# Performance work log

Measured on AMD Instinct MI355X. Metric: run time of the kernel, lower is better.

Reference implementation:

```python
"""One inference step of a hybrid streaming encoder trunk (DEPTH layers) for two request groups sharing weights.

Each layer: h = RMSNorm(x); ONE combined input projection h @ w_in whose columns are partitioned into
  [RWKV-7 group: r, k, v, decay-lora-in, iclr-lora-in, silu-gate z_a | short-conv group: B, C, xb, silu-gate z_b | merge gates g_a, g_b];
  branch A = RWKV-7 time mixing (token shift on its projected columns, data-dependent decay, vector-valued
  in-context learning rate, delta-rule state update, per-head GroupNorm + bonus), times silu(z_a), projected to D_MODEL;
  branch B = W_oB( B * silu(z_b) * causal_depthwise_conv3( C * xb ) );
  merge m = sigmoid(g_a) * out_a + sigmoid(g_b) * out_b; x += m @ w_out;
  per-layer input embedding: x += sigmoid(RMSNorm(x) @ w_ple_gate) * (p[i] @ w_ple).
Final RMSNorm.

Inputs:
  x_prompt (BATCH, SEQ, D_MODEL), x_sample (DEC_BATCH, DEC_SEQ, D_MODEL)
  state_wkv   (DEPTH, DEC_BATCH, N_HEADS_A, HEAD_DIM, HEAD_DIM)  RWKV-7 matrix state [value, key]
  state_shift (DEPTH, DEC_BATCH, SHIFT_COLS)  projected RWKV columns of the last frame (token-shift buffer)
  state_conv  (DEPTH, DEC_BATCH, CONV_W - 1, WIDTH_B)  last 2 gated conv-input rows
  p_prompt (DEPTH, BATCH, SEQ, PLE_DIM), p_sample (DEPTH, DEC_BATCH, DEC_SEQ, PLE_DIM)
  weights stacked with leading DEPTH axis.
Returns (y_prompt (BATCH, SEQ, D_MODEL), y_sample (DEC_BATCH, DEC_SEQ, D_MODEL),
  new_wkv_prompt (DEPTH, BATCH, N_HEADS_A, HEAD_DIM, HEAD_DIM), new_shift_prompt (DEPTH, BATCH, SHIFT_COLS),
  new_conv_prompt (DEPTH, BATCH, CONV_W - 1, WIDTH_B),
  new_wkv_sample (DEPTH, DEC_BATCH, N_HEADS_A, HEAD_DIM, HEAD_DIM), new_shift_sample (DEPTH, DEC_BATCH, SHIFT_COLS),
  new_conv_sample (DEPTH, DEC_BATCH, CONV_W - 1, WIDTH_B)).
"""
import math
import jax, jax.numpy as jnp
from jax import lax

D_MODEL = 1024
BATCH = 8
SEQ = 4096
DEPTH = 1
DEC_BATCH = 8
DEC_SEQ = 16

HEAD_DIM = 64
N_HEADS_A = D_MODEL // HEAD_DIM
WIDTH_A = N_HEADS_A * HEAD_DIM
DECAY_LORA = 64
ICLR_LORA = 64
WIDTH_B = D_MODEL
CONV_W = 3
PLE_DIM = 256
EPS = 1e-6
GN_EPS = 64e-5
DECAY_SCALE = math.exp(-0.5)
SHIFT_COLS = 3 * WIDTH_A + DECAY_LORA + ICLR_LORA + WIDTH_A
CONV_COLS = 4 * WIDTH_B
GATE_COLS = 2 * D_MODEL
IN_COLS = SHIFT_COLS + CONV_COLS + GATE_COLS


def rmsnorm(x, g):
    xf = x.astype(jnp.float32)
    y = xf * lax.rsqrt(jnp.mean(xf * xf, axis=-1, keepdims=True) + EPS)
    return (y * g.astype(jnp.float32)).astype(x.dtype)


def wkv7_scan(S0, r, w, kh, a, v, kt):
    """Per-token RWKV-7 recurrence. inputs (B,T,H,N) float32, S0 (B,H,N,N) as [value, key].
    S_t = S_{t-1} (diag(w_t) - kh_t^T (a_t*kh_t)) + v_t^T kt_t ;  y_t = S_t r_t."""
    def step(S, inp):
        r_t, w_t, kh_t, a_t, v_t, kt_t = inp
        sa = jnp.einsum('bhvk,bhk->bhv', S, kh_t)
        S = (S * w_t[:, :, None, :]
             - sa[..., None] * (a_t * kh_t)[:, :, None, :]
             + v_t[..., None] * kt_t[:, :, None, :])
        y_t = jnp.einsum('bhvk,bhk->bhv', S, r_t)
        return S, y_t
    xs = (jnp.moveaxis(r, 1, 0), jnp.moveaxis(w, 1, 0), jnp.moveaxis(kh, 1, 0),
          jnp.moveaxis(a, 1, 0), jnp.moveaxis(v, 1, 0), jnp.moveaxis(kt, 1, 0))
    S, ys = lax.scan(step, S0, xs)
    return jnp.moveaxis(ys, 0, 1), S


def hybrid_layer(x, p, wkv0, shift0, conv0, g_norm, w_in, mu_shift, w_decay0, w_decay2,
                 w_iclr0, w_iclr2, k_removal, k_replace, r_bonus, gn_w, gn_b, conv_w,
                 w_o_a, w_o_b, w_out, g_ple, w_ple_gate, w_ple):
    B_, T, _ = x.shape
    f32 = jnp.float32
    h = rmsnorm(x, g_norm)
    proj = h @ w_in
    pa = proj[..., :SHIFT_COLS]
    pb = proj[..., SHIFT_COLS:SHIFT_COLS + CONV_COLS]
    pg = proj[..., SHIFT_COLS + CONV_COLS:]

    pa_prev = jnp.concatenate([shift0[:, None, :].astype(pa.dtype), pa[:, :-1]], axis=1)
    pa_mix = pa + mu_shift * (pa_prev - pa)
    new_shift = pa[:, -1]
    r, k, v, w_lr, a_lr, z_a = jnp.split(
        pa_mix, [WIDTH_A, 2 * WIDTH_A, 3 * WIDTH_A, 3 * WIDTH_A + DECAY_LORA,
                 3 * WIDTH_A + DECAY_LORA + ICLR_LORA], axis=-1)
    r, k, v = r.astype(f32), k.astype(f32), v.astype(f32)
    d = w_decay0.astype(f32) + jnp.tanh(w_lr.astype(f32)) @ w_decay2.astype(f32)
    w = jnp.exp(-DECAY_SCALE * jax.nn.sigmoid(d))
    a = jax.nn.sigmoid(w_iclr0.astype(f32) + a_lr.astype(f32) @ w_iclr2.astype(f32))
    kappa = k * k_removal.astype(f32)
    kt = k * (1.0 + (a - 1.0) * k_replace.astype(f32))
    hs = (B_, T, N_HEADS_A, HEAD_DIM)
    r_h, w_h, a_h, v_h, kt_h = (t.reshape(hs) for t in (r, w, a, v, kt))
    kap_h = kappa.reshape(hs)
    kh_h = kap_h / jnp.maximum(jnp.linalg.norm(kap_h, axis=-1, keepdims=True), 1e-12)
    y, S = wkv7_scan(wkv0.astype(f32), r_h, w_h, kh_h, a_h, v_h, kt_h)
    mu = jnp.mean(y, axis=-1, keepdims=True)
    var = jnp.mean(jnp.square(y - mu), axis=-1, keepdims=True)
    yn = ((y - mu) * lax.rsqrt(var + GN_EPS)).reshape(B_, T, WIDTH_A)
    yn = yn * gn_w.astype(f32) + gn_b.astype(f32)
    bonus = jnp.sum(r_h * kt_h * r_bonus.astype(f32), axis=-1, keepdims=True) * v_h
    o_a = (yn + bonus.reshape(B_, T, WIDTH_A)).astype(x.dtype) * jax.nn.silu(z_a)
    out_a = o_a @ w_o_a

    gb, gc, xb, z_b = jnp.split(pb, 4, axis=-1)
    u = gc * xb
    u_pad = jnp.concatenate([conv0.astype(u.dtype), u], axis=1)
    cv = sum(conv_w[j] * u_pad[:, j:j + T] for j in range(CONV_W))
    new_conv = u_pad[:, -(CONV_W - 1):]
    out_b = (gb * cv * jax.nn.silu(z_b)) @ w_o_b

    g_a, g_b = jnp.split(jax.nn.sigmoid(pg), 2, axis=-1)
    x = x + (g_a * out_a + g_b * out_b) @ w_out

    x = x + jax.nn.sigmoid(rmsnorm(x, g_ple) @ w_ple_gate) * (p @ w_ple)
    return x, S.astype(x.dtype), new_shift, new_conv


def setup_inputs(seed: int = 0) -> dict:
    key = jax.random.key(seed)
    ks = jax.random.split(key, 32)
    nrm = lambda k, s, sc=1.0: jax.random.normal(k, s, jnp.float32) * sc
    L = DEPTH
    return {
        "x_prompt": nrm(ks[0], (BATCH, SEQ, D_MODEL)),
        "x_sample": nrm(ks[1], (DEC_BATCH, DEC_SEQ, D_MODEL)),
        "state_wkv": nrm(ks[2], (L, DEC_BATCH, N_HEADS_A, HEAD_DIM, HEAD_DIM), 0.5),
        "state_shift": nrm(ks[3], (L, DEC_BATCH, SHIFT_COLS)),
        "state_conv": nrm(ks[4], (L, DEC_BATCH, CONV_W - 1, WIDTH_B)),
        "p_prompt": nrm(ks[5], (L, BATCH, SEQ, PLE_DIM)),
        "p_sample": nrm(ks[6], (L, DEC_BATCH, DEC_SEQ, PLE_DIM)),
        "g_norm": 1.0 + nrm(ks[7], (L, D_MODEL), 0.02),
        "w_in": nrm(ks[8], (L, D_MODEL, IN_COLS), D_MODEL ** -0.5),
        "mu_shift": jax.random.uniform(ks[9], (L, SHIFT_COLS), jnp.float32),
        "w_decay0": jax.random.uniform(ks[10], (L, WIDTH_A), jnp.float32, -2.0, 2.0),
        "w_decay2": nrm(ks[11], (L, DECAY_LORA, WIDTH_A), 0.3 * DECAY_LORA ** -0.5),
        "w_iclr0": nrm(ks[12], (L, WIDTH_A), 0.1),
        "w_iclr2": nrm(ks[13], (L, ICLR_LORA, WIDTH_A), 0.3 * ICLR_LORA ** -0.5),
        "k_removal": 0.85 + nrm(ks[14], (L, WIDTH_A), 0.02),
        "k_replace": 1.0 + nrm(ks[15], (L, WIDTH_A), 0.02),
        "r_bonus": nrm(ks[16], (L, N_HEADS_A, HEAD_DIM), 0.1),
        "gn_w": 1.0 + nrm(ks[17], (L, WIDTH_A), 0.02),
        "gn_b": nrm(ks[18], (L, WIDTH_A), 0.01),
        "conv_w": nrm(ks[19], (L, CONV_W, WIDTH_B), CONV_W ** -0.5),
        "w_o_a": nrm(ks[20], (L, WIDTH_A, D_MODEL), WIDTH_A ** -0.5),
        "w_o_b": nrm(ks[21], (L, WIDTH_B, D_MODEL), WIDTH_B ** -0.5),
        "w_out": nrm(ks[22], (L, D_MODEL, D_MODEL), D_MODEL ** -0.5),
        "g_ple": 1.0 + nrm(ks[23], (L, D_MODEL), 0.02),
        "w_ple_gate": nrm(ks[24], (L, D_MODEL, D_MODEL), D_MODEL ** -0.5),
        "w_ple": nrm(ks[25], (L, PLE_DIM, D_MODEL), PLE_DIM ** -0.5),
        "g_final": 1.0 + nrm(ks[26], (D_MODEL,), 0.02),
    }


def reference(x_prompt, x_sample, state_wkv, state_shift, state_conv, p_prompt, p_sample,
              g_norm, w_in, mu_shift, w_decay0, w_decay2, w_iclr0, w_iclr2, k_removal,
              k_replace, r_bonus, gn_w, gn_b, conv_w, w_o_a, w_o_b, w_out, g_ple,
              w_ple_gate, w_ple, g_final):
    Bp = x_prompt.shape[0]
    xp, xs = x_prompt, x_sample
    wkv_p, shift_p, conv_p, wkv_s, shift_s, conv_s = [], [], [], [], [], []
    for i in range(DEPTH):
        params = (g_norm[i], w_in[i], mu_shift[i], w_decay0[i], w_decay2[i], w_iclr0[i],
                  w_iclr2[i], k_removal[i], k_replace[i], r_bonus[i], gn_w[i], gn_b[i],
                  conv_w[i], w_o_a[i], w_o_b[i], w_out[i], g_ple[i], w_ple_gate[i], w_ple[i])
        wkv0 = jnp.zeros((Bp, N_HEADS_A, HEAD_DIM, HEAD_DIM), jnp.float32)
        shift0 = jnp.zeros((Bp, SHIFT_COLS), xp.dtype)
        conv0 = jnp.zeros((Bp, CONV_W - 1, WIDTH_B), xp.dtype)
        xp, s1, s2, s3 = hybrid_layer(xp, p_prompt[i], wkv0, shift0, conv0, *params)
        wkv_p.append(s1); shift_p.append(s2); conv_p.append(s3)
        xs, t1, t2, t3 = hybrid_layer(xs, p_sample[i], state_wkv[i], state_shift[i],
                                      state_conv[i], *params)
        wkv_s.append(t1); shift_s.append(t2); conv_s.append(t3)
    y_prompt = rmsnorm(xp, g_final)
    y_sample = rmsnorm(xs, g_final)
    return (y_prompt, y_sample,
            jnp.stack(wkv_p), jnp.stack(shift_p), jnp.stack(conv_p),
            jnp.stack(wkv_s), jnp.stack(shift_s), jnp.stack(conv_s))
```

## Files before the change

kernel.hip:

```cpp
#include <hip/hip_runtime.h>
#include <cstdio>
#include <cstdint>

#ifndef MK_N_LAUNCHES
#define MK_N_LAUNCHES 1
#endif

#ifndef PROBE_PHASE
#define PROBE_PHASE -1
#endif
#define LAS __attribute__((address_space(3)))
#define GAS __attribute__((address_space(1)))
typedef _Float16 h16;
typedef _Float16 h16x8 __attribute__((ext_vector_type(8)));
typedef _Float16 h16x4 __attribute__((ext_vector_type(4)));
typedef float f32x4 __attribute__((ext_vector_type(4)));
typedef float f32x2 __attribute__((ext_vector_type(2)));
typedef unsigned u32x4 __attribute__((ext_vector_type(4)));
typedef GAS unsigned gu32;

constexpr int D = 1024, NP = 32768, NS = 128, MREAL = NP + NS, MP = 33024, NMT = MP / 256;
constexpr int SEQ = 4096, DSEQ = 16, NH = 16, HD = 64, PLE = 256;
constexpr int SHIFT_COLS = 4224, IN_COLS = 10368;
constexpr int W1_ROWS = 8448 + 2048;
constexpr float EPS = 1e-6f, GN_EPS = 64e-5f, DECAY_SCALE = 0.60653065971f;
constexpr size_t OFF_Y = 0, OFF_WKV_P = (size_t)MREAL * D, OFF_SHIFT_P = OFF_WKV_P + 8 * 16 * 64 * 64, OFF_CONV_P = OFF_SHIFT_P + 8 * SHIFT_COLS,
                 OFF_WKV_S = OFF_CONV_P + 8 * 2 * D, OFF_SHIFT_S = OFF_WKV_S + 8 * 16 * 64 * 64, OFF_CONV_S = OFF_SHIFT_S + 8 * SHIFT_COLS;
constexpr size_t MiB = 1u << 20;
constexpr size_t WS_CTL = 0, CTL_ZERO_BYTES = 131072;
static_assert((16384 + 128 * 64) * 4 <= 131072, "control words inside the per-call memset");
constexpr size_t WS_W1T = 1 * MiB, WS_WOA = 22 * MiB, WS_WOB = 24 * MiB, WS_WOUT = 26 * MiB, WS_WGATE = 28 * MiB, WS_WPLE = 30 * MiB;
constexpr size_t WS_W2T = 30 * MiB + 512 * 1024, WS_I2T = WS_W2T + 128 * 1024;
constexpr size_t WS_RSTD0 = 31 * MiB, WS_SIDE = 32 * MiB, WS_SSQ1 = 34 * MiB, WS_XCH = 37 * MiB;
constexpr size_t WS_XH = 40 * MiB, WS_PH = 105 * MiB, WS_R = 122 * MiB, WS_K = 187 * MiB, WS_V = 252 * MiB, WS_Z = 317 * MiB, WS_WA = 382 * MiB, WS_ACTB = 391 * MiB, WS_SIDEU = 456 * MiB, WS_SIDEP = 457 * MiB, WS_SIDEG = 458 * MiB, WS_END = 459 * MiB;
constexpr size_t SIDE_STRIDE = 256 * 1024;
constexpr int CW_BAR = 1024, CW_SUB = 512, CW_PANEL = 5120, CW_RDY = 16384, CW_MQ = 640;

constexpr int NWAVES = 8;
constexpr int RING_BYTES = 131072, SCAN_LDS_BYTES = 163072, LDSCTL_OFF = SCAN_LDS_BYTES, MISC_OFF = LDSCTL_OFF + 320, LDS_BYTES = 163840;

__device__ __forceinline__ int fresh_tid_w(int wave_s) { int lane; asm volatile("v_mbcnt_lo_u32_b32 %0, -1, 0\n\tv_mbcnt_hi_u32_b32 %0, -1, %0" : "=v"(lane)); return (wave_s << 6) | lane; }
__device__ __forceinline__ float fsigmoid(float x) { return __builtin_amdgcn_rcpf(1.0f + __expf(-x)); }
__device__ __forceinline__ float fsilu(float x) { return x * fsigmoid(x); }
__device__ __forceinline__ float ftanh(float x) { return 1.0f - 2.0f * __builtin_amdgcn_rcpf(__expf(2.0f * x) + 1.0f); }
__device__ __forceinline__ h16x4 cvt4(f32x4 v) { return __builtin_convertvector(v, h16x4); }
__device__ __forceinline__ h16x8 cvt8(f32x4 a, f32x4 b) { h16x4 x = cvt4(a), y = cvt4(b); return __builtin_shufflevector(x, y, 0, 1, 2, 3, 4, 5, 6, 7); }
__device__ __forceinline__ f32x4 up4(h16x4 v) { return __builtin_convertvector(v, f32x4); }

namespace pg {
constexpr int BM = 256, BK = 64, HALF = 128, HTB = HALF * BK * 2, NXCD = 8, WGM = 8;
__host__ __device__ __forceinline__ int lds_byte(int r, int c) { const int st = (r >> 4) * 2 + (c >> 5), rr = r & 15, cc = c & 31, ob = rr * 64 + cc * 2; return st * 1024 + (ob ^ (((ob >> 9) & 1) << 5)); }
__host__ __device__ __forceinline__ void stage_rc(int b, int& R, int& C) { const int st = b / 1024, sb = b % 1024, swz = sb ^ (((sb >> 9) & 1) << 5); R = (st >> 1) * 16 + swz / 64; C = (st & 1) * 32 + (swz % 64) / 2; }
__host__ __device__ __forceinline__ int perm32(int rho) { const int n = rho >> 4, i = rho & 15; return 8 * (i >> 2) + 4 * n + (i & 3); }

struct Unit { int pm, pn, kind; const char* A; const char* B; };

struct TileOrder {
    int nM, nN, nwg, G, c;
    __device__ void init(int nM_, int nN_, int G_, int c_) { nM = nM_; nN = nN_; nwg = nM * nN; G = G_; c = c_; }
    __device__ bool get(int i, int& pm, int& pn) const { return get_linear((long)i * G + c, pm, pn); }
    __device__ bool get_linear(long L, int& pm, int& pn) const {
        if (L >= nwg) return false;
        int wgid = (int)L; { const int q = nwg / NXCD, r = nwg % NXCD, xcd = wgid % NXCD, off = wgid / NXCD; wgid = (xcd < r ? xcd * (q + 1) : r * (q + 1) + (xcd - r) * q) + off; }
        const int nig = WGM * nN, gid = wgid / nig, fm = gid * WGM, gsz = (nM - fm) < WGM ? (nM - fm) : WGM;
        pm = fm + ((wgid % nig) % gsz); pn = (wgid % nig) / gsz; return true;
    }
};

template <class Sched, class Epi, bool APERM = false>
__device__ __forceinline__ void gemm_phase(LAS unsigned char* lds, const int wave_s, const int K, const Sched& S, const Epi& E) {
    const int tid = fresh_tid_w(wave_s), wid = wave_s, lane = tid & 63, wr = wid >> 2, wc = wid & 3, fr = lane & 15, fq = lane >> 4;
    const int nt = K / BK;
    unsigned voffA[2], voffB[2];
#pragma unroll
    for (int i = 0; i < 2; ++i) { int R, C; stage_rc(tid * 16 + i * 8192, R, C); const int Rb = (R & ~31) + perm32(R & 31);
        const int Ra = APERM ? (R & ~63) + 4 * (R & 15) + ((R & 63) >> 4) : R;
        voffA[i] = (unsigned)(Ra * K + C) * 2u; voffB[i] = (unsigned)(Rb * K + C) * 2u; }
    const size_t kstep = (size_t)(BK * 2);
    const size_t hstep = (size_t)HALF * K * 2;
    const unsigned ldsw = (unsigned)wid * 1024u;
    const int aoff = lds_byte(wr * 64 + fr, fq * 8), boff = lds_byte(wc * 32 + fr, fq * 8);
#define PG_SA(b, h) (((b) * 2 + (h)) * HTB)
#define PG_SB(b, h) ((4 + (b) * 2 + (h)) * HTB)
#define PG_STAGE(bufoff, gbase, voff) do { _Pragma("unroll") for (int _i = 0; _i < 2; ++_i) \
        __builtin_amdgcn_global_load_lds((const unsigned*)((const char*)(gbase) + (voff)[_i]), (LAS unsigned*)(lds + (bufoff) + ldsw + _i * 8192), 16, 0, 0); } while (0)
#define PG_LDA(dst, b, h) do { _Pragma("unroll") for (int m = 0; m < 4; ++m) _Pragma("unroll") for (int k = 0; k < 2; ++k) dst[m][k] = *(const LAS h16x8*)(lds + PG_SA(b, h) + aoff + m * 2048 + k * 1024); } while (0)
#define PG_LDB(dst, b, h) do { _Pragma("unroll") for (int n = 0; n < 2; ++n) _Pragma("unroll") for (int k = 0; k < 2; ++k) dst[n][k] = *(const LAS h16x8*)(lds + PG_SB(b, h) + boff + n * 2048 + k * 1024); } while (0)
#define PG_MMA(ai, bj, At, Bt) do { __builtin_amdgcn_s_setprio(1); _Pragma("unroll") for (int m = 0; m < 4; ++m) _Pragma("unroll") for (int n = 0; n < 2; ++n) _Pragma("unroll") for (int k = 0; k < 2; ++k) \
        acc[ai][bj][m][n] = __builtin_amdgcn_mfma_f32_16x16x32_f16(Bt[n][k], At[m][k], acc[ai][bj][m][n], 0, 0, 0); __builtin_amdgcn_s_setprio(0); } while (0)
#define PG_WAIT_V(n) asm volatile("s_waitcnt vmcnt(" #n ")" ::: "memory")
#define PG_WAIT_L(n) asm volatile("s_waitcnt lgkmcnt(" #n ")" ::: "memory")
#define PG_BAR __builtin_amdgcn_s_barrier()
#define PG_SCHED __builtin_amdgcn_sched_barrier(0)
    Unit cur, nxt; int ui = 0;
    if (!S.next(0, cur)) return;
    f32x4 acc[2][2][4][2];
#pragma unroll
    for (int a = 0; a < 2; ++a)
#pragma unroll
        for (int b = 0; b < 2; ++b)
#pragma unroll
            for (int m = 0; m < 4; ++m)
#pragma unroll
                for (int n = 0; n < 2; ++n) acc[a][b][m][n] = (f32x4){0.f, 0.f, 0.f, 0.f};
    h16x8 At[4][2], B0[2][2], B1[2][2];
    const char* cA = cur.A; const char* cB = cur.B;
    PG_STAGE(PG_SB(0, 0), cB, voffB); PG_STAGE(PG_SB(0, 1), cB + hstep, voffB); PG_STAGE(PG_SA(0, 0), cA, voffA); PG_STAGE(PG_SA(0, 1), cA + hstep, voffA);
    PG_STAGE(PG_SB(1, 0), cB + kstep, voffB); PG_STAGE(PG_SA(1, 0), cA + kstep, voffA); PG_STAGE(PG_SB(1, 1), cB + hstep + kstep, voffB);
    if (wr == 1) PG_BAR;
    PG_WAIT_V(8); PG_BAR;
    PG_WAIT_V(6); PG_BAR;
    for (;;) {
        const bool has_next = S.next(ui + 1, nxt);
        const char* nA = has_next ? nxt.A : cA; const char* nB = has_next ? nxt.B : cB;
        for (int t = 0; t < nt; t += 2) {
            const bool last = (t == nt - 2);
            const char* a1 = cA + (size_t)(t + 1) * kstep;
            const char* a2 = last ? nA : cA + (size_t)(t + 2) * kstep; const char* b2 = last ? nB : cB + (size_t)(t + 2) * kstep;
            const char* a3 = a2 + kstep; const char* b3 = b2 + kstep;
            PG_LDB(B0, 0, 0); PG_LDB(B1, 0, 1); PG_SCHED; PG_LDA(At, 0, 0); PG_STAGE(PG_SA(1, 1), a1 + hstep, voffA);
            PG_WAIT_V(8); PG_WAIT_L(0); PG_BAR; PG_MMA(0, 0, At, B0); PG_MMA(0, 1, At, B1); PG_BAR; PG_SCHED;
            PG_LDA(At, 0, 1); PG_STAGE(PG_SB(0, 0), b2, voffB); PG_STAGE(PG_SB(0, 1), b2 + hstep, voffB); PG_STAGE(PG_SA(0, 0), a2, voffA);
            PG_WAIT_V(8); PG_WAIT_L(0); PG_BAR; PG_MMA(1, 0, At, B0); PG_MMA(1, 1, At, B1); PG_BAR; PG_SCHED;
            PG_LDB(B0, 1, 0); PG_LDB(B1, 1, 1); PG_SCHED; PG_LDA(At, 1, 0); PG_STAGE(PG_SA(0, 1), a2 + hstep, voffA);
            PG_WAIT_V(8); PG_WAIT_L(0); PG_BAR; PG_MMA(0, 0, At, B0); PG_MMA(0, 1, At, B1); PG_BAR; PG_SCHED;
            PG_LDA(At, 1, 1); PG_STAGE(PG_SB(1, 0), b3, voffB); PG_STAGE(PG_SB(1, 1), b3 + hstep, voffB); PG_STAGE(PG_SA(1, 0), a3, voffA);
            PG_WAIT_V(8); PG_WAIT_L(0); PG_BAR; PG_MMA(1, 0, At, B0); PG_MMA(1, 1, At, B1); PG_BAR; PG_SCHED;
        }
        if (wr == 0) PG_BAR;
        E(acc, cur, wr, wc, fr, fq);
        if (!has_next) break;
#pragma unroll
        for (int a = 0; a < 2; ++a)
#pragma unroll
            for (int b = 0; b < 2; ++b)
#pragma unroll
                for (int m = 0; m < 4; ++m)
#pragma unroll
                    for (int n = 0; n < 2; ++n) acc[a][b][m][n] = (f32x4){0.f, 0.f, 0.f, 0.f};
        cur = nxt; cA = nA; cB = nB; ++ui;
        if (wr == 1) PG_BAR;
    }
    PG_WAIT_V(0);
    PG_BAR;
#undef PG_SA
#undef PG_SB
#undef PG_STAGE
#undef PG_LDA
#undef PG_LDB
#undef PG_MMA
#undef PG_WAIT_V
#undef PG_WAIT_L
#undef PG_BAR
#undef PG_SCHED
}
}

#define XB_TMO      128
#define XB_XCNT(j)  (256  + 64 * (j))
#define XB_XSUB(j)  (1280 + 64 * (j))
#define XB_XGEN(j)  (2304 + 64 * (j))
#define XB_TOP      3328
#define XB_TOPGEN   3392
#define XCD_BAR_WORDS 3456
#define XB_SPIN_CAP (1u << 22)
__device__ __forceinline__ unsigned xb_ld(unsigned* p)              { return __hip_atomic_load(p, __ATOMIC_RELAXED, __HIP_MEMORY_SCOPE_AGENT); }
__device__ __forceinline__ unsigned xb_add(unsigned* p, unsigned v) { return __hip_atomic_fetch_add(p, v, __ATOMIC_RELAXED, __HIP_MEMORY_SCOPE_AGENT); }
__device__ __forceinline__ unsigned xb_xcc_id() { return (unsigned)__builtin_amdgcn_s_getreg((3 << 11) | 20) & 0xFu; }
#define XB_SPIN(cond, bar) do { unsigned _sp = 0; while (cond) { __builtin_amdgcn_s_sleep(1); \
    if ((++_sp & 255u) == 0u) { if (xb_ld(&(bar)[XB_TMO])) break; if (_sp > XB_SPIN_CAP) { atomicAdd(&(bar)[XB_TMO], 1u); break; } } } } while (0)
struct XcdBarrier { unsigned* bar; unsigned x; volatile LAS unsigned* st; };
__device__ __forceinline__ XcdBarrier xcd_barrier_post(unsigned* bar, volatile LAS unsigned* st, int wave_s) {
    XcdBarrier b; b.bar = bar; b.x = xb_xcc_id(); b.st = st;
    if (fresh_tid_w(wave_s) == 0) (void)xb_add(&bar[XB_XCNT(b.x)], 1u);
    return b;
}
__device__ __forceinline__ void xcd_barrier_complete(unsigned* bar, unsigned x, unsigned& nloc, unsigned& nx) {
    const unsigned G = gridDim.x * gridDim.y * gridDim.z;
    unsigned sum, cnt, mine, sp = 0u;
    for (;;) {
        sum = 0u; cnt = 0u; mine = 0u;
#pragma unroll
        for (unsigned j = 0; j < 16; ++j) { const unsigned c = xb_ld(&bar[XB_XCNT(j)]); sum += c; cnt += (c > 0u) ? 1u : 0u; mine = (j == x) ? c : mine; }
        if (sum == G) break;
        __builtin_amdgcn_s_sleep(1);
        if ((++sp & 255u) == 0u) { if (xb_ld(&bar[XB_TMO])) break; if (sp > XB_SPIN_CAP) { atomicAdd(&bar[XB_TMO], 1u); break; } }
    }
    nloc = mine > 0u ? mine : 1u; nx = cnt > 0u ? cnt : 1u;
}
// ... 675 lines not shown
#pragma unroll
                for (int p = 0; p < 2; ++p) { kf[p] = __builtin_shufflevector(ldR(CB + CH_KT, c15, 32 * p + 4 * g), ldR(CB + CH_KT, c15, 32 * p + 16 + 4 * g), 0, 1, 2, 3, 4, 5, 6, 7);
                    rf[p] = __builtin_shufflevector(ldR(CB + CH_RT, c15, 32 * p + 4 * g), ldR(CB + CH_RT, c15, 32 * p + 16 + 4 * g), 0, 1, 2, 3, 4, 5, 6, 7); }
                f32x4 mk = z4, nk = z4, nbm = z4;
#pragma unroll
                for (int p = 0; p < 2; ++p) { mk = __builtin_amdgcn_mfma_f32_16x16x32_f16(kf[p], qf[p], mk, 0, 0, 0); nk = __builtin_amdgcn_mfma_f32_16x16x32_f16(kf[p], rf[p], nk, 0, 0, 0); nbm = __builtin_amdgcn_mfma_f32_16x16x32_f16(bf[p], rf[p], nbm, 0, 0, 0); }
#pragma unroll
                for (int i = 0; i < 4; ++i) { const int u = 4 * g + i; if (!(u < c15)) mk[i] = 0.f; if (!(u <= c15)) { nk[i] = 0.f; nbm[i] = 0.f; } }
                const int o = (c15 * 16 + 4 * g) * 2;
                *(LAS h16x4*)(CB + CH_MK + o) = cvt4(mk); *(LAS h16x4*)(CB + CH_NK + o) = cvt4(nk); *(LAS h16x4*)(CB + CH_NB + o) = cvt4(nbm);
                { LAS float* e8 = (LAS float*)(CB + CH_E8) + lane; LAS float* e16 = (LAS float*)(CB + CH_E16) + lane; const float rf = *e8; *e8 = __builtin_amdgcn_exp2f(rf); *e16 = __builtin_amdgcn_exp2f(*e16 - rf); }
            }
        }
        SBAR();
        if (wave < 4) {
            const int troff = ((4 * g + (c15 >> 2)) * RS + 4 * (c15 & 3)) * 2;
            for (int c = 0; c < nch; ++c) {
                const LAS unsigned char* B = L + c * CH_BYTES;
                f32x4 e8[4], e16[4]; h16x4 q[4], r[4], ktr[4], btr[4];
#pragma unroll
                for (int kt = 0; kt < 4; ++kt) { e8[kt] = *(const LAS f32x4*)(B + CH_E8 + (16 * kt + 4 * g) * 4); q[kt] = ldR(B + CH_QT, c15, 16 * kt + 4 * g); }
                const h16x4 vh = ldtr(B + CH_VT + troff + 16 * wave * 2), mk = ldS(B + CH_MK, c15, 4 * g), ti = ldS(B + CH_TI, c15, 4 * g), nk = ldS(B + CH_NK, c15, 4 * g), nbm = ldS(B + CH_NB, c15, 4 * g);
#pragma unroll
                for (int kt = 0; kt < 4; ++kt) { r[kt] = ldR(B + CH_RT, c15, 16 * kt + 4 * g); ktr[kt] = ldtr(B + CH_KT + troff + 16 * kt * 2); btr[kt] = ldtr(B + CH_BT + troff + 16 * kt * 2);
                    e16[kt] = *(const LAS f32x4*)(B + CH_E16 + (16 * kt + 4 * g) * 4); }
                f32x4 S8[4]; h16x4 s8h[4];
#pragma unroll
                for (int kt = 0; kt < 4; ++kt) { S8[kt] = S[kt] * e8[kt]; s8h[kt] = cvt4(S8[kt]); }
                const f32x4 z4 = (f32x4){0.f, 0.f, 0.f, 0.f};
                const h16x8 s01 = __builtin_shufflevector(s8h[0], s8h[1], 0, 1, 2, 3, 4, 5, 6, 7), s23 = __builtin_shufflevector(s8h[2], s8h[3], 0, 1, 2, 3, 4, 5, 6, 7);
                f32x4 Pa = mm16(mk, vh, z4);
                Pa = __builtin_amdgcn_mfma_f32_16x16x32_f16(__builtin_shufflevector(q[0], q[1], 0, 1, 2, 3, 4, 5, 6, 7), s01, Pa, 0, 0, 0);
                const f32x4 Pb = __builtin_amdgcn_mfma_f32_16x16x32_f16(__builtin_shufflevector(q[2], q[3], 0, 1, 2, 3, 4, 5, 6, 7), s23, z4, 0, 0, 0);
                const f32x4 sg = mm16(ti, cvt4(Pa + Pb), z4);
                const h16x4 sn = -cvt4(sg);
                f32x4 Ya = mm16(nk, vh, z4);
                Ya = __builtin_amdgcn_mfma_f32_16x16x32_f16(__builtin_shufflevector(r[0], r[1], 0, 1, 2, 3, 4, 5, 6, 7), s01, Ya, 0, 0, 0);
                f32x4 Yb = __builtin_amdgcn_mfma_f32_16x16x32_f16(__builtin_shufflevector(r[2], r[3], 0, 1, 2, 3, 4, 5, 6, 7), s23, z4, 0, 0, 0);
#pragma unroll
                for (int kt = 0; kt < 4; ++kt) S8[kt] = mm16(ktr[kt], vh, S8[kt]);
                Yb = mm16(nbm, sn, Yb);
#pragma unroll
                for (int kt = 0; kt < 4; ++kt) S[kt] = mm16(btr[kt], sn, S8[kt]) * e16[kt];
                const f32x4 Y = Ya + Yb;
#pragma unroll
                for (int i = 0; i < 4; ++i) *(LAS float*)(L + OFF_YY + ((16 * c + 4 * g + i) * 64 + 16 * wave + c15) * 4) = Y[i];
            }
        }
        asm volatile("s_waitcnt vmcnt(0)" ::: "memory");
        SBAR();
        {
            const int t = tid >> 3, vg = tid & 7, v0 = 8 * vg;
            if (t < nb) {
                const f32x4 y0 = *(const LAS f32x4*)(L + OFF_YY + (t * 64 + v0) * 4), y1 = *(const LAS f32x4*)(L + OFF_YY + (t * 64 + v0 + 4) * 4);
                float y[8] = {y0.x, y0.y, y0.z, y0.w, y1.x, y1.y, y1.z, y1.w};
                float s = 0.f;
#pragma unroll
                for (int j = 0; j < 8; ++j) s += y[j];
                s += dppf<0xB1>(s); s += dppf<0x4E>(s); s += dppf<0x141>(s);
                const float mean = s * (1.0f / 64.0f); float q = 0.f;
#pragma unroll
                for (int j = 0; j < 8; ++j) { y[j] -= mean; q += y[j] * y[j]; }
                q += dppf<0xB1>(q); q += dppf<0x4E>(q); q += dppf<0x141>(q);
                const float rstd = __builtin_amdgcn_rsqf(q * (1.0f / 64.0f) + GN_EPS);
                const float bonus = *(const LAS float*)(L + OFF_BON + t * 4) + *(const LAS float*)(L + OFF_BON + (64 + t) * 4);
                const h16x8 vv = *(const LAS h16x8*)(L + (t >> 4) * CH_BYTES + CH_VT + ((t & 15) * RS + v0) * 2);
                const h16x8 sz = *(const LAS h16x8*)(L + OFF_SZ + (t * 64 + v0) * 2);
                const f32x4 gw0 = CT4(9, v0), gw1 = CT4(9, v0 + 4), gb0 = CT4(10, v0), gb1 = CT4(10, v0 + 4);
                h16x8 o;
#pragma unroll
                for (int j = 0; j < 8; ++j) o[j] = (h16)((y[j] * rstd * (j < 4 ? gw0[j & 3] : gw1[j & 3]) + (j < 4 ? gb0[j & 3] : gb1[j & 3]) + bonus * (float)vv[j]) * (float)sz[j]);
                if (!dry) { char* zp = Zb + (size_t)(row0 + t0 + t) * 2048 + 128 * h + 16 * vg; const u32x4 ov = __builtin_bit_cast(u32x4, o);
                    asm volatile("global_store_dwordx4 %0, %1, off sc1\n\ts_nop 1" :: "v"(zp), "v"(ov) : "memory"); }
            }
        }
        if (!samp && (t0 & 255) == 192) {
            asm volatile("s_waitcnt vmcnt(0)" ::: "memory");
            SBAR();
            if (tid == 0 && !dry) __hip_atomic_fetch_add((unsigned*)(F.ctl + CW_RDY) + 64 * (b * 16 + (t0 >> 8)), 1u, __ATOMIC_RELAXED, __HIP_MEMORY_SCOPE_AGENT);
        } else SBAR();
    }
#undef CT4
#undef CT1
#undef RAW8
#undef RAWW8
    if (wave < 4 && !dry) {
#pragma unroll
        for (int kt = 0; kt < 4; ++kt) *(f32x4*)(out + (samp ? OFF_WKV_S : OFF_WKV_P) + ((size_t)(b * 16 + h) * 64 + 16 * wave + c15) * 64 + 16 * kt + 4 * g) = S[kt];
    }
    asm volatile("s_waitcnt vmcnt(0)" ::: "memory");
    __syncthreads();
}
__device__ __forceinline__ void conv_pass(Frame& F, int part, int nparts) {
    const int tid_ = fresh_tid_w(F.wave_s);
    float* out = F.out; unsigned char* ws = F.ws; const float* cw = F.in[IN_CONVW]; h16* AB = (h16*)(ws + WS_ACTB);
    for (int it = part * 512 + tid_; it < (NMT - 1) * 2 * 128; it += nparts * 512) {
        const int c8 = (it & 127) * 8, m = (it >> 7) & 1, pm = it >> 8;
        if ((pm & 15) == 0) continue;
        const float* sp = (const float*)(ws + WS_SIDEP) + (size_t)pm * 2048 + m * 1024 + c8; const float* sg = (const float*)(ws + WS_SIDEG) + (size_t)pm * 2048 + m * 1024 + c8;
        const float* su = (const float*)(ws + WS_SIDEU) + (size_t)(pm - 1) * 2048 + c8;
        h16x8 o;
#pragma unroll
        for (int j = 0; j < 8; ++j) { const float um2 = su[j], um1 = su[1024 + j];
            const float extra = m == 0 ? cw[c8 + j] * um2 + cw[D + c8 + j] * um1 : cw[c8 + j] * um1;
            o[j] = (h16)(sp[j] + sg[j] * extra); }
        *(h16x8*)(AB + ((size_t)pm * 256 + m) * D + c8) = o;
    }
    for (int it = part * 512 + tid_; it < NS * 128; it += nparts * 512) {
        const int row = NP + (it >> 7), c8 = (it & 127) * 8, rr = row - NP, t = rr & (DSEQ - 1), b = rr >> 4;
        const h16x8 u0 = *(const h16x8*)(rowptr16(out, ws, 0, row) + c8), gz = *(const h16x8*)(rowptr16(out, ws, 1, row) + c8);
        float um1[8], um2[8];
        if (t >= 1) { const h16x8 v = *(const h16x8*)(rowptr16(out, ws, 0, row - 1) + c8);
#pragma unroll
            for (int j = 0; j < 8; ++j) um1[j] = (float)v[j]; }
        else {
#pragma unroll
            for (int j = 0; j < 8; ++j) um1[j] = F.in[IN_ST_CONV][((size_t)b * 2 + 1) * D + c8 + j]; }
        if (t >= 2) { const h16x8 v = *(const h16x8*)(rowptr16(out, ws, 0, row - 2) + c8);
#pragma unroll
            for (int j = 0; j < 8; ++j) um2[j] = (float)v[j]; }
        else {
#pragma unroll
            for (int j = 0; j < 8; ++j) um2[j] = F.in[IN_ST_CONV][((size_t)b * 2 + t) * D + c8 + j]; }
        h16x8 o;
#pragma unroll
        for (int j = 0; j < 8; ++j) { const float cv = cw[c8 + j] * um2[j] + cw[D + c8 + j] * um1[j] + cw[2 * D + c8 + j] * (float)u0[j]; o[j] = (h16)((float)gz[j] * cv); }
        *(h16x8*)(AB + (size_t)row * D + c8) = o;
    }
    for (int i = part * 512 + tid_; i < (MP - MREAL) * 128; i += nparts * 512) { h16x8 z;
#pragma unroll
        for (int j = 0; j < 8; ++j) z[j] = (h16)0.f;
        *(h16x8*)(AB + (size_t)MREAL * D + (size_t)i * 8) = z; }
}

constexpr int N_PHASES = 6;
__device__ __forceinline__ void merge_queue(Frame& F, const float* rstd0, bool wait_helpers) {
    unsigned char* ws = F.ws;
    for (;;) {
        if (fresh_tid_w(F.wave_s) == 0) {
            unsigned sp = 0;
            if (wait_helpers) { unsigned* hd = (unsigned*)(F.ctl + CW_SUB); while (xb_ld(hd) < 2u * (unsigned)(F.G - 128)) { __builtin_amdgcn_s_sleep(8); if (++sp > (1u << 24)) break; } }
            const unsigned idx = xb_add((unsigned*)(F.ctl + CW_MQ), 1u);
            if (idx < 512u) {
                unsigned* rdy = (unsigned*)(F.ctl + CW_RDY) + 64 * (((idx >> 2) & 7) * 16 + (idx >> 5)); sp = 0;
                while (xb_ld(rdy) < 16u) { __builtin_amdgcn_s_sleep(8); if (++sp > (1u << 24)) break; }
                __builtin_amdgcn_fence(__ATOMIC_ACQUIRE, "agent");
                asm volatile("s_waitcnt vmcnt(0)" ::: "memory");
            }
            F.MISC[0] = idx;
        }
        __syncthreads();
        const unsigned idx = (unsigned)__builtin_amdgcn_readfirstlane((int)F.MISC[0]);
        if (idx >= 512u) break;
        SchedList3 S{ws, (int)(((idx >> 2) & 7) * 16 + (idx >> 5)), (int)(idx & 3), 1, 0x2}; Epi3 E{F.out, ws, rstd0};
        pg::gemm_phase(F.lds, F.wave_s, D, S, E);
    }
}
__global__ void __launch_bounds__(NWAVES * 64, 2) mk_fwd(Args args) {
    extern __shared__ __attribute__((aligned(16))) unsigned char lds[];
    Frame F;
    F.lds = (LAS unsigned char*)lds; F.MISC = (volatile LAS unsigned*)(F.lds + MISC_OFF);
    F.wave_s = __builtin_amdgcn_readfirstlane((int)threadIdx.x >> 6);
    F.G = gridDim.x; F.bx = blockIdx.x; F.in = args.in; F.out = args.out; F.ws = args.ws;
    F.ctl = (gu32*)(args.ws + WS_CTL);
    for (int u = fresh_tid_w(F.wave_s); u < (LDS_BYTES - LDSCTL_OFF) / 4; u += NWAVES * 64) ((LAS unsigned*)(F.lds + LDSCTL_OFF))[u] = 0u;
    __syncthreads();
    XcdBarrier bar; bar.bar = (unsigned*)(F.ctl + CW_BAR); bar.x = 0; bar.st = nullptr;
    const int lo = args.ph_lo, hi = args.ph_hi;
    if (hi - lo > 1) bar = xcd_barrier_post((unsigned*)(F.ctl + CW_BAR), F.MISC + 8, F.wave_s);
#define IN(k) (lo <= (k) && (k) < hi)
#define SEAM(k) do { if (IN(k) && IN((k) + 1)) xcd_barrier(bar, F.wave_s); } while (0)
    unsigned char* ws = args.ws;
    const float* rstd0 = (const float*)(ws + WS_RSTD0);
#define REPS(k) _Pragma("unroll") for (int _r = (PROBE_PHASE == (k)) ? 0 : 1; _r < 2; ++_r)
    if (IN(0)) { REPS(0) { p0_prologue(F); asm volatile("s_waitcnt vmcnt(0)" ::: "memory"); __syncthreads(); } SEAM(0); }
    if (IN(1)) {
        REPS(1) {
        Sched1 S; S.o.init(NMT, 33, F.G, F.bx); S.A = (const char*)ws + WS_XH; S.B = (const char*)ws + WS_W1T;
        Epi1 E{F.out, ws, rstd0, F.in[IN_CONVW], F.lds + RING_BYTES};
        pg::gemm_phase<Sched1, Epi1, true>(F.lds, F.wave_s, D, S, E);
        { constexpr int NLAST = NMT * 33 - 16 * 256;
          if (_r == 1 && F.bx >= NLAST) p0_deferred(F, F.bx - NLAST, 256 - NLAST); } }
        SEAM(1);
    }
    if (IN(2)) {
        REPS(2) {
        scan_head_v2(F, F.bx, _r == 0);
        if (F.bx < 128 && _r == 1) merge_queue(F, rstd0, true);
        if (F.bx >= 128 && _r == 1) {
            const int c = F.bx - 128;
            conv_pass(F, c, F.G - 128);
            sub_barrier((unsigned*)(F.ctl + CW_SUB), (unsigned)(F.G - 128), F.wave_s);
            if (c < 4) {
                unsigned* c4 = (unsigned*)(F.ctl + CW_SUB + 64);
                { SchedList3 S{ws, NMT - 1, c, 4, 0x2310}; Epi3 E{F.out, ws, rstd0}; pg::gemm_phase(F.lds, F.wave_s, D, S, E); }
                sub_barrier(c4, 4u, F.wave_s);
                { SchedOne S{(const char*)ws + WS_R, (const char*)ws + WS_WOUT, NMT - 1, c, D}; Epi4 E{ws, F.in[IN_X_P], F.in[IN_X_S]}; pg::gemm_phase(F.lds, F.wave_s, D, S, E); }
                sub_barrier(c4, 8u, F.wave_s);
                { SchedOne S{(const char*)ws + WS_K, (const char*)ws + WS_WGATE, NMT - 1, c, D}; Epi5a E{ws}; pg::gemm_phase(F.lds, F.wave_s, D, S, E); }
                asm volatile("s_waitcnt vmcnt(0)" ::: "memory"); __syncthreads();
                { SchedOne S{(const char*)ws + WS_PH, (const char*)ws + WS_WPLE, NMT - 1, c, PLE}; Epi5b E{F.out, ws, F.in[IN_GFINAL], F.ctl, F.lds + RING_BYTES}; pg::gemm_phase(F.lds, F.wave_s, PLE, S, E); }
            }
            { SchedH S; S.o.init(NMT - 1, 4, 1, 0); S.ws = ws; S.c = c;
              Epi3 E{F.out, ws, rstd0};
              pg::gemm_phase(F.lds, F.wave_s, D, S, E); }
            sub_barrier((unsigned*)(F.ctl + CW_SUB), 2u * (unsigned)(F.G - 128), F.wave_s);
            merge_queue(F, rstd0, false);
        } }
        SEAM(2);
    }
    if (IN(4)) {
        REPS(4) {
        Sched4 S; S.o.init(NMT - 1, 4, F.G, F.bx); S.A = (const char*)ws + WS_R; S.B = (const char*)ws + WS_WOUT;
        Epi4 E{ws, F.in[IN_X_P], F.in[IN_X_S]};
        pg::gemm_phase(F.lds, F.wave_s, D, S, E); }
        SEAM(4);
    }
    if (IN(5)) {
        REPS(5) { Sched4 S; S.o.init(NMT - 1, 4, F.G, F.bx); S.A = (const char*)ws + WS_K; S.B = (const char*)ws + WS_WGATE;
          Epi5a E{ws}; pg::gemm_phase(F.lds, F.wave_s, D, S, E); }
        asm volatile("s_waitcnt vmcnt(0)" ::: "memory"); __syncthreads();
        { Sched5b S; S.o.init(NMT - 1, 4, F.G, F.bx); S.A = (const char*)ws + WS_PH; S.B = (const char*)ws + WS_WPLE;
          Epi5b E{F.out, ws, F.in[IN_GFINAL], F.ctl, F.lds + RING_BYTES}; pg::gemm_phase(F.lds, F.wave_s, PLE, S, E); }
    }
#undef REPS
#undef IN
#undef SEAM
}

extern "C" void kernel_launch(void* const* d_in, const int* in_sizes, int n_in, void* d_out, int out_size, void* d_ws, size_t ws_size, hipStream_t stream) {
    static int grid = 0;
    if (grid == 0) {
        if (n_in != 27 || ws_size < WS_END) { fprintf(stderr, "kernel_launch: unexpected shapes (n_in %d, ws %zu)\n", n_in, ws_size); grid = -1; return; }
        int dev = 0, cus = 0;
        if (hipGetDevice(&dev) != hipSuccess || hipDeviceGetAttribute(&cus, hipDeviceAttributeMultiprocessorCount, dev) != hipSuccess) { grid = -1; return; }
        if (hipFuncSetAttribute((const void*)mk_fwd, hipFuncAttributeMaxDynamicSharedMemorySize, LDS_BYTES) != hipSuccess) { fprintf(stderr, "kernel_launch: hipFuncSetAttribute failed\n"); grid = -1; return; }
        int per_cu = 0;
        if (hipOccupancyMaxActiveBlocksPerMultiprocessor(&per_cu, (const void*)mk_fwd, NWAVES * 64, LDS_BYTES) != hipSuccess || per_cu < 1) { fprintf(stderr, "kernel_launch: occupancy query says %d\n", per_cu); }
        (void)hipGetLastError();
        if (cus < 256) { fprintf(stderr, "kernel_launch: needs 256 CUs, got %d\n", cus); grid = -1; return; }
        grid = 256;
    }
    if (grid < 0) return;
    (void)hipMemsetAsync((char*)d_ws + WS_CTL, 0, CTL_ZERO_BYTES, stream);
    Args a{};
    for (int i = 0; i < 27; ++i) a.in[i] = (const float*)d_in[i];
    a.out = (float*)d_out; a.ws = (unsigned char*)d_ws;
    if (MK_N_LAUNCHES == 1) { a.ph_lo = 0; a.ph_hi = N_PHASES; a.li = PROBE_PHASE; hipLaunchKernelGGL(mk_fwd, dim3(grid), dim3(NWAVES * 64), LDS_BYTES, stream, a); }
    else for (int li = 0; li < N_PHASES; ++li) { a.ph_lo = li; a.ph_hi = li + 1; a.li = PROBE_PHASE; hipLaunchKernelGGL(mk_fwd, dim3(grid), dim3(NWAVES * 64), LDS_BYTES, stream, a); }
}
```

Baseline: 1.340 ms.

## Replace grid barrier before out-projection with per-tile readiness counters and work queue

Merge-phase tiles now bump a per-row-panel counter when they finish, and phase 4 (the w_out projection with residual add) pulls tiles from eight XCD-striped atomic queues. Each tile waits only until its four merge tiles for that panel are done, replacing the full grid barrier between phases 2 and 4. This lets the out-projection overlap with stragglers of the merge GEMM. The cost is extra atomics and spin-waiting, plus relying on the control words being zeroed each call.

```diff
diff --git a/kernel.hip b/kernel.hip
--- a/kernel.hip
+++ b/kernel.hip
@@ -34,7 +34,7 @@
 constexpr size_t WS_RSTD0 = 31 * MiB, WS_SIDE = 32 * MiB, WS_SSQ1 = 34 * MiB, WS_XCH = 37 * MiB;
 constexpr size_t WS_XH = 40 * MiB, WS_PH = 105 * MiB, WS_R = 122 * MiB, WS_K = 187 * MiB, WS_V = 252 * MiB, WS_Z = 317 * MiB, WS_WA = 382 * MiB, WS_ACTB = 391 * MiB, WS_SIDEU = 456 * MiB, WS_SIDEP = 457 * MiB, WS_SIDEG = 458 * MiB, WS_END = 459 * MiB;
 constexpr size_t SIDE_STRIDE = 256 * 1024;
-constexpr int CW_BAR = 1024, CW_SUB = 512, CW_PANEL = 5120, CW_RDY = 16384, CW_MQ = 640;
+constexpr int CW_BAR = 1024, CW_SUB = 512, CW_PANEL = 5120, CW_RDY = 16384, CW_MQ = 640, CW_P4Q = 768, CW_MRG = 24576;
 
 constexpr int NWAVES = 8;
 constexpr int RING_BYTES = 131072, SCAN_LDS_BYTES = 163072, LDSCTL_OFF = SCAN_LDS_BYTES, MISC_OFF = LDSCTL_OFF + 320, LDS_BYTES = 163840;
@@ -1016,7 +1016,31 @@
         __syncthreads();
         const unsigned idx = (unsigned)__builtin_amdgcn_readfirstlane((int)F.MISC[0]);
         if (idx >= 512u) break;
-        SchedList3 S{ws, (int)(((idx >> 2) & 7) * 16 + (idx >> 5)), (int)(idx & 3), 1, 0x2}; Epi3 E{F.out, ws, rstd0};
+        const int pm = (int)(((idx >> 2) & 7) * 16 + (idx >> 5));
+        SchedList3 S{ws, pm, (int)(idx & 3), 1, 0x2}; Epi3 E{F.out, ws, rstd0};
+        pg::gemm_phase(F.lds, F.wave_s, D, S, E);
+        if (fresh_tid_w(F.wave_s) == 0) { __builtin_amdgcn_fence(__ATOMIC_RELEASE, "agent"); asm volatile("s_waitcnt vmcnt(0)" ::: "memory"); xb_add((unsigned*)(F.ctl + CW_MRG) + 64 * pm, 1u); }
+    }
+}
+__device__ __forceinline__ void p4_queue(Frame& F) {
+    unsigned char* ws = F.ws;
+    int qi = 0;
+    for (;;) {
+        if (fresh_tid_w(F.wave_s) == 0) {
+            unsigned got = 0xFFFFFFFFu;
+            while (qi < 8) { const unsigned x = (unsigned)((F.bx + qi) & 7); const unsigned idx = xb_add((unsigned*)(F.ctl + CW_P4Q) + 32 * x, 1u); if (idx < 64u) { got = x * 64u + idx; break; } ++qi; }
+            if (got != 0xFFFFFFFFu) {
+                unsigned* m = (unsigned*)(F.ctl + CW_MRG) + 64 * (16 * (got >> 6) + ((got & 63u) >> 2)); unsigned sp = 0;
+                while (xb_ld(m) < 4u) { __builtin_amdgcn_s_sleep(8); if (++sp > (1u << 24)) break; }
+                __builtin_amdgcn_fence(__ATOMIC_ACQUIRE, "agent");
+                asm volatile("s_waitcnt vmcnt(0)" ::: "memory");
+            }
+            F.MISC[0] = got;
+        }
+        __syncthreads();
+        const unsigned got = (unsigned)__builtin_amdgcn_readfirstlane((int)F.MISC[0]);
+        if (got == 0xFFFFFFFFu) break;
+        SchedOne S{(const char*)ws + WS_R, (const char*)ws + WS_WOUT, (int)(16 * (got >> 6) + ((got & 63u) >> 2)), (int)(got & 3u), D}; Epi4 E{ws, F.in[IN_X_P], F.in[IN_X_S]};
         pg::gemm_phase(F.lds, F.wave_s, D, S, E);
     }
 }
@@ -1071,13 +1095,10 @@
             sub_barrier((unsigned*)(F.ctl + CW_SUB), 2u * (unsigned)(F.G - 128), F.wave_s);
             merge_queue(F, rstd0, false);
         } }
-        SEAM(2);
+        if (!(IN(4))) SEAM(2);
     }
     if (IN(4)) {
-        REPS(4) {
-        Sched4 S; S.o.init(NMT - 1, 4, F.G, F.bx); S.A = (const char*)ws + WS_R; S.B = (const char*)ws + WS_WOUT;
-        Epi4 E{ws, F.in[IN_X_P], F.in[IN_X_S]};
-        pg::gemm_phase(F.lds, F.wave_s, D, S, E); }
+        p4_queue(F);
         SEAM(4);
     }
     if (IN(5)) {
```

Result: no change. 1.328 ms (-0.9%).
